# Kernel tuning notes

Measured on AMD Instinct MI355X. Metric: run time of the kernel, lower is better.

The kernel has to match this reference:

```python
import math
import jax, jax.numpy as jnp
from jax import lax

D_MODEL = 1024
BATCH = 8
SEQ = 2048
DEPTH = 1
DEC_BATCH = 32
DEC_SEQ = 32
PAST_LEN = 4096

CHUNK = 64
Q_BLOCK = 128
D_INNER = 2 * D_MODEL
SSM_HEAD_DIM = 64
SSM_HEADS = D_INNER // SSM_HEAD_DIM
SSM_GROUPS = 8
HEADS_PER_GROUP = SSM_HEADS // SSM_GROUPS
SSM_STATE = 128
CONV_WIDTH = 4
CONV_DIM = D_INNER + 2 * SSM_GROUPS * SSM_STATE
MLA_HEADS = 16
QK_NOPE = 128
QK_ROPE = 64
V_HEAD = 128
Q_RANK = 512
KV_RANK = 512
ROPE_THETA = 10000.0
ATTN_SCALE = (QK_NOPE + QK_ROPE) ** -0.5
D_FF = 4 * D_MODEL
RMS_EPS = 1e-6
LN_EPS = 1e-5
ALPHA = (2 * DEPTH) ** 0.25
BETA = (8 * DEPTH) ** -0.25
IN_SPLITS = [2 * D_MODEL,
             2 * D_MODEL + D_INNER,
             2 * D_MODEL + D_INNER + CONV_DIM,
             2 * D_MODEL + D_INNER + CONV_DIM + SSM_HEADS,
             2 * D_MODEL + D_INNER + CONV_DIM + SSM_HEADS + Q_RANK]
IN_COLS = 2 * D_MODEL + D_INNER + CONV_DIM + SSM_HEADS + Q_RANK + KV_RANK + QK_ROPE


def _rmsnorm(t):
    tf = t.astype(jnp.float32)
    return (tf * lax.rsqrt(jnp.mean(tf * tf, axis=-1, keepdims=True) + RMS_EPS)).astype(t.dtype)


def _layernorm(t, g, b):
    tf = t.astype(jnp.float32)
    mu = jnp.mean(tf, axis=-1, keepdims=True)
    var = jnp.mean(jnp.square(tf - mu), axis=-1, keepdims=True)
    return ((tf - mu) * lax.rsqrt(var + LN_EPS)).astype(t.dtype) * g + b


def _rope(t, pos):
    inv = ROPE_THETA ** (-jnp.arange(0, QK_ROPE, 2, dtype=jnp.float32) / QK_ROPE)
    ang = pos.astype(jnp.float32)[:, None] * inv[None, :]
    cos = jnp.cos(ang)[None, :, None, :].astype(t.dtype)
    sin = jnp.sin(ang)[None, :, None, :].astype(t.dtype)
    t1, t2 = jnp.split(t, 2, axis=-1)
    return jnp.concatenate([t1 * cos - t2 * sin, t1 * sin + t2 * cos], axis=-1)


def _causal_conv(xbc, conv_state, conv_w, conv_b):
    L = xbc.shape[1]
    xp = jnp.concatenate([conv_state, xbc], axis=1)
    out = conv_b + sum(xp[:, k:k + L] * conv_w[k] for k in range(CONV_WIDTH))
    return jax.nn.silu(out), xp[:, L:]


def _ssd(xh, dt, a, bm, cm, s0, chunk):
    bsz, L = xh.shape[:2]
    nc = L // chunk

    def blocks(t):
        return jnp.moveaxis(t.reshape(bsz, nc, chunk, *t.shape[2:]), 1, 0)

    causal = jnp.tril(jnp.ones((chunk, chunk), dtype=bool))[None, :, :, None, None]

    def step(s, inp):
        xc, dtc, bc, cc = inp
        dtype = xc.dtype
        acum = jnp.cumsum((dtc * a).astype(jnp.float32), axis=1)
        seg = jnp.where(causal, acum[:, :, None] - acum[:, None, :], -jnp.inf)
        xdt = xc * dtc[..., None]
        cb = jnp.einsum('bign,bjgn->bijg', cc, bc)
        y = jnp.einsum('bijg,bijgr,bjgrp->bigrp', cb, jnp.exp(seg).astype(dtype), xdt)
        y = y + jnp.einsum('bign,bgrpn->bigrp', cc, s) * jnp.exp(acum).astype(dtype)[..., None]
        w_end = jnp.exp(acum[:, -1:] - acum).astype(dtype)
        s_new = (s * jnp.exp(acum[:, -1]).astype(dtype)[..., None, None]
                 + jnp.einsum('bjgr,bjgn,bjgrp->bgrpn', w_end, bc, xdt))
        return s_new.astype(s.dtype), y

    s_fin, ys = lax.scan(step, s0, (blocks(xh), blocks(dt), blocks(bm), blocks(cm)))
    return jnp.moveaxis(ys, 0, 1).reshape(xh.shape), s_fin


def _mla_attend(q_nope, q_pe, ckv, kpe, w_uk, w_uv, q_pos, k_pos):
    q_lat = jnp.einsum('bqhd,chd->bqhc', q_nope, w_uk)
    s = (jnp.einsum('bqhc,bkc->bhqk', q_lat, ckv)
         + jnp.einsum('bqhr,bkr->bhqk', q_pe, kpe)).astype(jnp.float32) * ATTN_SCALE
    mask = (k_pos[None, :] // CHUNK) <= (q_pos[:, None] // CHUNK)
    p = jax.nn.softmax(jnp.where(mask[None, None], s, -jnp.inf), axis=-1).astype(ckv.dtype)
    o_lat = jnp.einsum('bhqk,bkc->bqhc', p, ckv)
    return jnp.einsum('bqhc,chv->bqhv', o_lat, w_uv)


def _layer(x, pos0, lp, past):
    bsz, L, _ = x.shape
    dtype = x.dtype
    proj = x @ lp['w_in']
    gate_pre, z, xbc, dt_raw, q_a, kv_a = jnp.split(proj, IN_SPLITS, axis=-1)
    g_ssm, g_mla = jnp.split(jax.nn.sigmoid(gate_pre + lp['b_gate']), 2, axis=-1)
    pos = pos0 + jnp.arange(L, dtype=jnp.int32)

    if past is None:
        conv_state = jnp.zeros((bsz, CONV_WIDTH - 1, CONV_DIM), dtype)
        s0 = jnp.zeros((bsz, SSM_GROUPS, HEADS_PER_GROUP, SSM_HEAD_DIM, SSM_STATE), dtype)
        chunk = CHUNK
    else:
        conv_state = past['conv']
        s0 = past['ssm'].reshape(bsz, SSM_GROUPS, HEADS_PER_GROUP, SSM_HEAD_DIM, SSM_STATE)
        chunk = L
    xbc, conv_new = _causal_conv(xbc, conv_state, lp['conv_w'], lp['conv_b'])
    xs, bm, cm = jnp.split(xbc, [D_INNER, D_INNER + SSM_GROUPS * SSM_STATE], axis=-1)
    xh = xs.reshape(bsz, L, SSM_GROUPS, HEADS_PER_GROUP, SSM_HEAD_DIM)
    bm = bm.reshape(bsz, L, SSM_GROUPS, SSM_STATE)
    cm = cm.reshape(bsz, L, SSM_GROUPS, SSM_STATE)
    dt = jax.nn.softplus(dt_raw + lp['dt_bias']).reshape(bsz, L, SSM_GROUPS, HEADS_PER_GROUP)
    a = -jnp.exp(lp['a_log']).reshape(SSM_GROUPS, HEADS_PER_GROUP)
    yh, s_fin = _ssd(xh, dt, a, bm, cm, s0, chunk)
    yh = yh + xh * lp['d_skip'].reshape(SSM_GROUPS, HEADS_PER_GROUP, 1)
    yg = (yh.reshape(bsz, L, D_INNER) * jax.nn.silu(z)).reshape(bsz, L, SSM_GROUPS, D_INNER // SSM_GROUPS)
    yg = _rmsnorm(yg).reshape(bsz, L, D_INNER) * lp['ssm_norm_g']
    y_ssm = yg @ lp['w_ssm_proj']

    q = ((_rmsnorm(q_a) * lp['q_norm_g']) @ lp['w_q_b']).reshape(bsz, L, MLA_HEADS, QK_NOPE + QK_ROPE)
    q_nope, q_pe = jnp.split(q, [QK_NOPE], axis=-1)
    q_pe = _rope(q_pe, pos)
    ckv, kpe = jnp.split(kv_a, [KV_RANK], axis=-1)
    ckv = _rmsnorm(ckv) * lp['kv_norm_g']
    kpe = _rope(kpe[:, :, None, :], pos)[:, :, 0, :]
    if past is None:
        def block(i):
            q0 = i * Q_BLOCK
            return _mla_attend(lax.dynamic_slice_in_dim(q_nope, q0, Q_BLOCK, axis=1),
                               lax.dynamic_slice_in_dim(q_pe, q0, Q_BLOCK, axis=1),
                               ckv, kpe, lp['w_uk'], lp['w_uv'],
                               q0 + jnp.arange(Q_BLOCK, dtype=jnp.int32), pos)
        o = lax.map(block, jnp.arange(L // Q_BLOCK, dtype=jnp.int32))
        o = jnp.moveaxis(o, 0, 1).reshape(bsz, L, MLA_HEADS * V_HEAD)
    else:
        ckv_all = jnp.concatenate([past['ckv'], ckv], axis=1)
        kpe_all = jnp.concatenate([past['kpe'], kpe], axis=1)
        k_pos = jnp.arange(ckv_all.shape[1], dtype=jnp.int32)
        o = _mla_attend(q_nope, q_pe, ckv_all, kpe_all, lp['w_uk'], lp['w_uv'], pos, k_pos)
        o = o.reshape(bsz, L, MLA_HEADS * V_HEAD)
    y_mla = o @ lp['w_mla_proj']

    mix = (g_ssm * y_ssm + g_mla * y_mla) @ lp['w_out']
    h = _layernorm(ALPHA * x + mix, lp['ln1_g'], lp['ln1_b'])
    ff = jnp.square(jax.nn.relu(h @ lp['w_up'])) @ lp['w_down']
    y = _layernorm(ALPHA * h + ff, lp['ln2_g'], lp['ln2_b'])
    s_fin = s_fin.reshape(bsz, SSM_HEADS, SSM_HEAD_DIM, SSM_STATE)
    return y, ckv, kpe, s_fin, conv_new


def setup_inputs(seed: int = 0) -> dict:
    key = jax.random.key(seed)
    ks = jax.random.split(key, 32)
    f32 = jnp.float32
    nrm = lambda k, shape, s: jax.random.normal(k, shape, f32) * s
    dt0 = jnp.exp(jax.random.uniform(ks[8], (DEPTH, SSM_HEADS), f32) * (math.log(0.1) - math.log(0.001)) + math.log(0.001))
    return {
        'x_prompt': nrm(ks[0], (BATCH, SEQ, D_MODEL), 1.0),
        'x_sample': nrm(ks[1], (DEC_BATCH, DEC_SEQ, D_MODEL), 1.0),
        'cache_ckv': nrm(ks[2], (DEPTH, DEC_BATCH, PAST_LEN, KV_RANK), 1.0),
        'cache_kpe': nrm(ks[3], (DEPTH, DEC_BATCH, PAST_LEN, QK_ROPE), 1.0),
        'state_ssm': nrm(ks[4], (DEPTH, DEC_BATCH, SSM_HEADS, SSM_HEAD_DIM, SSM_STATE), 0.5),
        'state_conv': nrm(ks[5], (DEPTH, DEC_BATCH, CONV_WIDTH - 1, CONV_DIM), 1.0),
        'w_in': nrm(ks[6], (DEPTH, D_MODEL, IN_COLS), D_MODEL ** -0.5),
        'b_gate': nrm(ks[7], (DEPTH, 2 * D_MODEL), 0.02),
        'conv_w': nrm(ks[9], (DEPTH, CONV_WIDTH, CONV_DIM), CONV_WIDTH ** -0.5),
        'conv_b': nrm(ks[10], (DEPTH, CONV_DIM), 0.02),
        'dt_bias': dt0 + jnp.log(-jnp.expm1(-dt0)),
        'a_log': jnp.log(jax.random.uniform(ks[11], (DEPTH, SSM_HEADS), f32, 1.0, 16.0)),
        'd_skip': 1.0 + nrm(ks[12], (DEPTH, SSM_HEADS), 0.02),
        'ssm_norm_g': 1.0 + nrm(ks[13], (DEPTH, D_INNER), 0.02),
        'w_ssm_proj': nrm(ks[14], (DEPTH, D_INNER, D_MODEL), BETA * D_INNER ** -0.5),
        'q_norm_g': 1.0 + nrm(ks[15], (DEPTH, Q_RANK), 0.02),
        'w_q_b': nrm(ks[16], (DEPTH, Q_RANK, MLA_HEADS * (QK_NOPE + QK_ROPE)), Q_RANK ** -0.5),
        'kv_norm_g': 1.0 + nrm(ks[17], (DEPTH, KV_RANK), 0.02),
        'w_uk': nrm(ks[18], (DEPTH, KV_RANK, MLA_HEADS, QK_NOPE), KV_RANK ** -0.5),
        'w_uv': nrm(ks[19], (DEPTH, KV_RANK, MLA_HEADS, V_HEAD), BETA * KV_RANK ** -0.5),
        'w_mla_proj': nrm(ks[20], (DEPTH, MLA_HEADS * V_HEAD, D_MODEL), BETA * (MLA_HEADS * V_HEAD) ** -0.5),
        'w_out': nrm(ks[21], (DEPTH, D_MODEL, D_MODEL), BETA * D_MODEL ** -0.5),
        'ln1_g': 1.0 + nrm(ks[22], (DEPTH, D_MODEL), 0.02),
        'ln1_b': nrm(ks[23], (DEPTH, D_MODEL), 0.02),
        'w_up': nrm(ks[24], (DEPTH, D_MODEL, D_FF), BETA * D_MODEL ** -0.5),
        'w_down': nrm(ks[25], (DEPTH, D_FF, D_MODEL), BETA * D_FF ** -0.5),
        'ln2_g': 1.0 + nrm(ks[26], (DEPTH, D_MODEL), 0.02),
        'ln2_b': nrm(ks[27], (DEPTH, D_MODEL), 0.02),
    }


def reference(x_prompt, x_sample, cache_ckv, cache_kpe, state_ssm, state_conv,
              w_in, b_gate, conv_w, conv_b, dt_bias, a_log, d_skip, ssm_norm_g, w_ssm_proj,
              q_norm_g, w_q_b, kv_norm_g, w_uk, w_uv, w_mla_proj, w_out,
              ln1_g, ln1_b, w_up, w_down, ln2_g, ln2_b):
    yp, ys = x_prompt, x_sample
    st_p, st_s = [], []
    for i in range(DEPTH):
        lp = dict(w_in=w_in[i], b_gate=b_gate[i], conv_w=conv_w[i], conv_b=conv_b[i],
                  dt_bias=dt_bias[i], a_log=a_log[i], d_skip=d_skip[i], ssm_norm_g=ssm_norm_g[i],
                  w_ssm_proj=w_ssm_proj[i], q_norm_g=q_norm_g[i], w_q_b=w_q_b[i],
                  kv_norm_g=kv_norm_g[i], w_uk=w_uk[i], w_uv=w_uv[i], w_mla_proj=w_mla_proj[i],
# ... rest of the reference not shown
```

## Files before the change

kernel.hip:

```cpp
#include <hip/hip_runtime.h>
#include <cstdio>
#include <cstdint>

#ifndef MK_PER_PHASE
#define MK_PER_PHASE 0
#endif

#ifndef DIAG_REP
#define DIAG_REP 0
#endif
#ifndef DIAG_DUP_G1
#define DIAG_DUP_G1 1
#define DIAG_DUP_G2 1
#define DIAG_DUP_SSD 1
#define DIAG_DUP_ATT 0
#define DIAG_SMODE 0
#define DIAG_PMODE 0
#endif
#define NREP(k) (((DIAG_REP >> (k)) & 1) ? 2 : 1)
#define LAS __attribute__((address_space(3)))
#define GAS __attribute__((address_space(1)))
typedef unsigned short bf16_t;
typedef short bf16x8 __attribute__((ext_vector_type(8)));
typedef float f32x4 __attribute__((ext_vector_type(4)));
// ... 203 lines not shown
    if (threadIdx.x == 0) (void)xb_add(&bar[XB_XCNT(b.x)], 1u);
    return b;
}
__device__ __forceinline__ void xcd_barrier_complete(unsigned* bar, unsigned x, unsigned& nloc, unsigned& nx) {
    const unsigned G = gridDim.x * gridDim.y * gridDim.z;
    unsigned sum, cnt, mine, sp = 0u;
    for (;;) {
        sum = 0u; cnt = 0u; mine = 0u;
#pragma unroll
        for (unsigned j = 0; j < 16; ++j) { const unsigned c = xb_ld(&bar[XB_XCNT(j)]); sum += c; cnt += (c > 0u) ? 1u : 0u; mine = (j == x) ? c : mine; }
        if (sum == G) break;
        __builtin_amdgcn_s_sleep(1);
        if ((++sp & 255u) == 0u) { if (xb_ld(&bar[XB_TMO])) break; if (sp > XB_SPIN_CAP) { atomicAdd(&bar[XB_TMO], 1u); break; } }
    }
    nloc = mine > 0u ? mine : 1u; nx = cnt > 0u ? cnt : 1u;
}
__device__ __forceinline__ void xcd_barrier(const XcdBarrier& b) {
    asm volatile("s_waitcnt vmcnt(0)" ::: "memory");
    __syncthreads();
    if (threadIdx.x == 0) {
        unsigned* bar = b.bar;
        __builtin_amdgcn_s_waitcnt(0);
        unsigned nloc = b.st[0], nx = b.st[1];
        if (nloc == 0u) { xcd_barrier_complete(bar, b.x, nloc, nx); b.st[0] = nloc; b.st[1] = nx; }
        const unsigned old = xb_add(&bar[XB_XSUB(b.x)], 1u);
        const unsigned gen = old / nloc;
        if (old + 1u == (gen + 1u) * nloc) {
            __builtin_amdgcn_fence(__ATOMIC_RELEASE, "agent");
            asm volatile("s_waitcnt vmcnt(0)" ::: "memory");
            const unsigned og = xb_add(&bar[XB_TOP], 1u);
            const unsigned tg = og / nx;
            if (og + 1u == (tg + 1u) * nx) xb_add(&bar[XB_TOPGEN], 1u);
            else XB_SPIN(xb_ld(&bar[XB_TOPGEN]) == tg, bar);
            __builtin_amdgcn_fence(__ATOMIC_ACQUIRE, "agent");
            xb_add(&bar[XB_XGEN(b.x)], 1u);
            asm volatile("s_waitcnt vmcnt(0)" ::: "memory");
        } else {
            XB_SPIN(xb_ld(&bar[XB_XGEN(b.x)]) == gen, bar);
            __builtin_amdgcn_fence(__ATOMIC_ACQUIRE, "agent");
            asm volatile("s_waitcnt vmcnt(0)" ::: "memory");
        }
    }
    __syncthreads();
}

struct Args { const float* in[28]; float* out; unsigned char* ws; int ph_lo, ph_hi; };
struct Frame {
    LAS unsigned char* lds;
    int tid, lane, wave, vcu, G;
    unsigned char* ws; float* out;
};

__device__ __forceinline__ void p0_transpose_item(const float* W, int K, int N, bf16_t* WT, int ldt, int k0, int n0, int drow0, LAS float* scr, int lane) {
#pragma unroll 8
    for (int i = 0; i < 32; ++i) { const int kk = 2 * i + (lane >> 5); scr[kk * 33 + (lane & 31)] = W[(size_t)(k0 + kk) * N + n0 + (lane & 31)]; }
    LDS_WAIT(); asm volatile("" ::: "memory");
    const int c = lane & 7;
#pragma unroll
    for (int j = 0; j < 4; ++j) { const int n = (lane >> 3) + 8 * j; const LAS float* s = scr + (8 * c) * 33 + n;
        u32x4 o; o.x = pk2(s[0 * 33], s[1 * 33]); o.y = pk2(s[2 * 33], s[3 * 33]); o.z = pk2(s[4 * 33], s[5 * 33]); o.w = pk2(s[6 * 33], s[7 * 33]);
        *(u32x4*)(WT + (size_t)(drow0 + n) * ldt + k0 + 8 * c) = o; }
    LDS_WAIT(); asm volatile("" ::: "memory");
}
__device__ __forceinline__ int win_dst_col(int n0) {
    if (n0 < 8192) return n0;
    if (n0 < 8224) return 9280 + (n0 - 8192);
    if (n0 < 8736) return 8192 + (n0 - 8224);
    if (n0 < 9248) return 8704 + (n0 - 8736);
    return 9216 + (n0 - 9248);
}
struct TItem { const float* W; int K, N; bf16_t* WT; int kind; };

__device__ __forceinline__ void p0_prologue(Frame& F, const Args& args) {
    LAS float* scr = (LAS float*)(F.lds + F.wave * 16384);
    const int gw = F.vcu * NWAVES + F.wave, NGW = F.G * NWAVES, lane = F.lane;
    unsigned char* ws = F.ws;
    {
        const float* Ws[9] = {args.in[6], args.in[16], args.in[18], args.in[19], args.in[14], args.in[20], args.in[21], args.in[24], args.in[25]};
        const int Ks[9] = {1024, 512, 512, 512, 2048, 2048, 1024, 1024, 4096};
        const int Ns[9] = {IN_COLS, 3072, 2048, 2048, 1024, 1024, 1024, 4096, 1024};
        const size_t Os[9] = {WS_WIN, WS_WQ, WS_WUK, WS_WUV, WS_WSSM, WS_WMLA, WS_WOUT, WS_WUP, WS_WDOWN};
        int base = 0;
#pragma unroll
        for (int w = 0; w < 9; ++w) {
            const int nblk = Ns[w] / 32, nitems = (Ks[w] / 64) * nblk;
            int first = gw - (base % NGW); if (first < 0) first += NGW;
            for (int it = first; it < nitems; it += NGW) {
                const int kb = it / nblk, nb = it % nblk, n0 = 32 * nb;
                const int drow0 = (w == 0) ? win_dst_col(n0) : n0;
                p0_transpose_item(Ws[w], Ks[w], Ns[w], (bf16_t*)(ws + Os[w]), Ks[w], 64 * kb, n0, drow0, scr, lane);
            }
            base += nitems;
        }
    }
    const int gt = F.vcu * NTHREADS + F.tid, NGT = F.G * NTHREADS;
    for (int i = gt; i < 20480; i += NGT) ((u32x4*)(ws + WS_WIN + (size_t)9312 * 1024 * 2))[i] = (u32x4){0u, 0u, 0u, 0u};
    {
        const f32x4* xp = (const f32x4*)args.in[0]; const f32x4* xs = (const f32x4*)args.in[1]; u32x4* xb = (u32x4*)(ws + WS_XB);
        const int n8p = MP * D_MODEL / 8, n8 = M * D_MODEL / 8;
        for (int i = gt; i < n8; i += NGT) {
            const f32x4* src = (i < n8p) ? xp + 2 * (size_t)i : xs + 2 * (size_t)(i - n8p);
            const f32x4 a = src[0], b = src[1];
            xb[i] = (u32x4){pk2(a.x, a.y), pk2(a.z, a.w), pk2(b.x, b.y), pk2(b.z, b.w)};
        }
    }
    {
        const f32x4* src = (const f32x4*)args.in[18]; u32x4* dst = (u32x4*)(ws + WS_WUKB);
        for (int i = gt; i < 512 * 2048 / 8; i += NGT) { const f32x4 a = src[2 * (size_t)i], b = src[2 * (size_t)i + 1]; dst[i] = (u32x4){pk2(a.x, a.y), pk2(a.z, a.w), pk2(b.x, b.y), pk2(b.z, b.w)}; }
        for (int i = gt; i < 64; i += NGT) dst[512 * 2048 / 8 + i] = (u32x4){0u, 0u, 0u, 0u};
    }
    {
        const float* wq = args.in[16]; u32x4* dst = (u32x4*)(ws + WS_BQL);
        for (int i = gt; i < 16 * 512 * 32; i += NGT) {
            const int d8 = i & 31, r = (i >> 5) & 511, h = i >> 14;
            u32x4 o = (u32x4){0u, 0u, 0u, 0u};
            if (d8 < 16) { const f32x4* s = (const f32x4*)(wq + (size_t)r * 3072 + h * 192 + d8 * 8); const f32x4 a = s[0], b = s[1]; o = (u32x4){pk2(a.x, a.y), pk2(a.z, a.w), pk2(b.x, b.y), pk2(b.z, b.w)}; }
            dst[i] = o;
        }
    }
    {
        float* ct = (float*)(ws + WS_ROPE); float* st = ct + 2080 * 32;
        for (int i = gt; i < 2080 * 32; i += NGT) {
            const int p = i >> 5, j = i & 31; const float pos = (float)(p < 2048 ? p : 4096 + (p - 2048));
            const float inv = powf(10000.0f, -(float)(2 * j) / 64.0f); const float ang = pos * inv;
            ct[i] = cosf(ang); st[i] = sinf(ang);
        }
    }
    {
        const float* cc = args.in[2]; const float* ck = args.in[3]; bf16_t* dst = (bf16_t*)(ws + WS_CACHE);
        const int npieces = DEC_BATCH * PAST * 72;
        for (int i = gt; i < npieces; i += NGT) {
            const int pc = i % 72, row = i / 72, b = row >> 12, kv = row & 4095;
            const float* src = (pc < 64) ? cc + (size_t)row * 512 + pc * 8 : ck + (size_t)row * 64 + (pc - 64) * 8;
            const f32x4 a = *(const f32x4*)src, c = *(const f32x4*)(src + 4);
            *(u32x4*)(dst + ((size_t)b * KVLEN + kv) * 576 + pc * 8) = (u32x4){pk2(a.x, a.y), pk2(a.z, a.w), pk2(c.x, c.y), pk2(c.z, c.w)};
        }
    }
}

struct EpiStore {
    static constexpr bool PERM = true;
    bf16_t *b0, *b1, *b2, *b3; int l0, l1, l2, l3;
    __device__ __forceinline__ void operator()(const f32x4 (&acc)[2][2][4][2], const pg8::Unit& u, int wr, int wc, int fr, int fq) const {
        bf16_t* b = (u.seg == 0) ? b0 : (u.seg == 1) ? b1 : (u.seg == 2) ? b2 : b3;
        const int ld = (u.seg == 0) ? l0 : (u.seg == 1) ? l1 : (u.seg == 2) ? l2 : l3;
        bf16_t* p = b + (size_t)(u.pm * 256 + wr * 64 + fr) * ld + u.pn * 256 + wc * 32 + 8 * fq;
#pragma unroll
        for (int ai = 0; ai < 2; ++ai)
#pragma unroll
            for (int m = 0; m < 4; ++m) { bf16_t* rowp = p + (size_t)(ai * 128 + m * 16) * ld;
#pragma unroll
                for (int bj = 0; bj < 2; ++bj) { const f32x4 v0 = acc[ai][bj][m][0], v1 = acc[ai][bj][m][1];
                    *(u32x4*)(rowp + bj * 128) = (u32x4){pg8::cvt_pk_bf16(v0[0], v0[1]), pg8::cvt_pk_bf16(v0[2], v0[3]), pg8::cvt_pk_bf16(v1[0], v1[1]), pg8::cvt_pk_bf16(v1[2], v1[3])}; } }
    }
};

struct EpiProj {
    static constexpr bool PERM = true;
    unsigned char* ws; float* out;
    __device__ __forceinline__ void operator()(const f32x4 (&acc)[2][2][4][2], const pg8::Unit& u, int wr, int wc, int fr, int fq) const {
        const int row0 = u.pm * 256 + wr * 64 + fr, colt = wc * 32 + 8 * fq;
        if (u.pn < 32) {
            bf16_t* base; int ldc, c0;
            if (u.pn < 8) { base = (bf16_t*)(ws + WS_G); ldc = 2048; c0 = u.pn * 256; }
            else if (u.pn < 16) { base = (bf16_t*)(ws + WS_Z); ldc = 2048; c0 = (u.pn - 8) * 256; }
            else { base = (bf16_t*)(ws + WS_XBC); ldc = 4096; c0 = (u.pn - 16) * 256; }
#pragma unroll
            for (int ai = 0; ai < 2; ++ai)
#pragma unroll
                for (int m = 0; m < 4; ++m) { const int row = row0 + ai * 128 + m * 16; bf16_t* rowp = base + (size_t)row * ldc + c0 + colt;
#pragma unroll
                    for (int bj = 0; bj < 2; ++bj) { const f32x4 v0 = acc[ai][bj][m][0], v1 = acc[ai][bj][m][1];
                        *(u32x4*)(rowp + bj * 128) = (u32x4){pg8::cvt_pk_bf16(v0[0], v0[1]), pg8::cvt_pk_bf16(v0[2], v0[3]), pg8::cvt_pk_bf16(v1[0], v1[1]), pg8::cvt_pk_bf16(v1[2], v1[3])}; } }
            if (u.pn >= 16 && ((u.pm & 7) == 7 || u.pm >= MP / 256)) {
#pragma unroll
                for (int ai = 0; ai < 2; ++ai)
#pragma unroll
                    for (int m = 0; m < 4; ++m) { const int row = row0 + ai * 128 + m * 16;
                        long off = -1;
                        if (row < MP) { const int t = row & 2047; if (t >= 2045) off = (long)O_CONVP + ((long)(row >> 11) * 3 + (t - 2045)) * 4096; }
                        else { const int q = (row - MP) & 31; if (q >= 29) off = (long)O_CONVS + ((long)((row - MP) >> 5) * 3 + (q - 29)) * 4096; }
                        if (off >= 0) { float* cp = out + off + c0 + colt;
#pragma unroll
                            for (int bj = 0; bj < 2; ++bj) { *(f32x4*)(cp + bj * 128) = acc[ai][bj][m][0]; *(f32x4*)(cp + bj * 128 + 4) = acc[ai][bj][m][1]; } } }
            }
        } else {
            float* base = (float*)(ws + WS_SMALL); const int c0 = (u.pn - 32) * 256;
#pragma unroll
// ... 63 lines not shown
    u32x4 hv[3];
    if (t0 == 0) {
        if (prompt) { hv[0] = hv[1] = hv[2] = (u32x4){0u, 0u, 0u, 0u}; }
        else { const float* sc = args.in[5] + (size_t)((r0 - MP) >> 5) * 3 * 4096 + ch;
#pragma unroll
            for (int k = 0; k < 3; ++k) { const f32x4 a = *(const f32x4*)(sc + k * 4096), c = *(const f32x4*)(sc + k * 4096 + 4); hv[k] = (u32x4){pk2(a.x, a.y), pk2(a.z, a.w), pk2(c.x, c.y), pk2(c.z, c.w)}; } }
    } else {
#pragma unroll
        for (int k = 0; k < 3; ++k) hv[k] = *(const u32x4*)(xbc + (size_t)(r0 - 3 + k) * 4096 + ch);
    }
#pragma unroll
    for (int e = 0; e < 4; ++e) { h0[2 * e] = bflo(hv[0][e]); h0[2 * e + 1] = bfhi(hv[0][e]); h1[2 * e] = bflo(hv[1][e]); h1[2 * e + 1] = bfhi(hv[1][e]); h2[2 * e] = bflo(hv[2][e]); h2[2 * e + 1] = bfhi(hv[2][e]); }
    u32x4 rv[8];
#pragma unroll
    for (int i = 0; i < 8; ++i) rv[i] = *(const u32x4*)(xbc + (size_t)(r0 + i) * 4096 + ch);
    bf16_t* dst = (ch < 2048) ? (bf16_t*)(ws + WS_XACT) + (size_t)r0 * 2048 + ch : (bf16_t*)(ws + WS_BCACT) + (size_t)r0 * 2048 + (ch - 2048);
#pragma unroll
    for (int i = 0; i < 8; ++i) {
        float x[8], o[8];
#pragma unroll
        for (int e = 0; e < 4; ++e) { x[2 * e] = bflo(rv[i][e]); x[2 * e + 1] = bfhi(rv[i][e]); }
#pragma unroll
        for (int e = 0; e < 8; ++e) { o[e] = siluf_(bv[e] + wv[0][e] * h0[e] + wv[1][e] * h1[e] + wv[2][e] * h2[e] + wv[3][e] * x[e]); h0[e] = h1[e]; h1[e] = h2[e]; h2[e] = x[e]; }
        *(u32x4*)(dst + (size_t)i * 2048) = (u32x4){pk2(o[0], o[1]), pk2(o[2], o[3]), pk2(o[4], o[5]), pk2(o[6], o[7])};
    }
}

namespace ssd {
constexpr int SC = 272, SX = 144;
constexpr int L_CT = 0, L_BN = L_CT + 64 * SC, L_SB = L_BN + 64 * SC, L_XT = L_SB + 64 * SC, L_XS = L_XT + 64 * SX, L_MM = L_XS + 64 * SX, L_YO = L_MM + 64 * SX, L_SCAL = L_YO + 64 * SX, L_END = L_SCAL + 1024;
static_assert(L_END <= LDSCTL_OFF, "ssd LDS map");
typedef short v4i16 __attribute__((ext_vector_type(4)));
__device__ __forceinline__ v4i16 tr16(LAS const unsigned char* p) { return __builtin_amdgcn_ds_read_tr16_b64_v4i16((LAS v4i16*)p); }
}
__device__ __forceinline__ void ssd_item(Frame& F, const Args& args, int item) {
    using namespace ssd;
    LAS unsigned char* lds = F.lds;
    int tid_o = F.tid; asm volatile("" : "+v"(tid_o));
    const int tid = tid_o, lane = tid & 63, w = F.wave, g = lane >> 4, c16 = lane & 15;
    const bool sample = item >= 256;
    const int bb = sample ? (item - 256) >> 5 : item >> 5, h = item & 31, grp = h >> 2;
    const int nchunks = sample ? 1 : 32, nvalid = sample ? 32 : 64;
    const int rowbase = sample ? MP + bb * 32 : bb * 2048;
    unsigned char* ws = F.ws;
    const bf16_t* xact = (const bf16_t*)(ws + WS_XACT); const bf16_t* bcact = (const bf16_t*)(ws + WS_BCACT); const bf16_t* zbuf = (const bf16_t*)(ws + WS_Z); const float* dtbuf = (const float*)(ws + WS_DT);
    const float a_h = -__expf(args.in[11][h]); const float d_h = args.in[12][h];
    const int it = w >> 1, half = w & 1;
    f32x4 st[4];
#pragma unroll
    for (int nt = 0; nt < 4; ++nt) st[nt] = (f32x4){0.f, 0.f, 0.f, 0.f};
    if (sample) {
        const float* s0 = args.in[4] + ((size_t)(bb * 32 + h) * 64) * 128;
#pragma unroll
        for (int nt = 0; nt < 4; ++nt)
#pragma unroll
            for (int r = 0; r < 4; ++r) st[nt][r] = s0[(size_t)(16 * it + 4 * g + r) * 128 + 16 * (4 * half + nt) + c16];
    }
    __syncthreads();
#pragma unroll
    for (int nt = 0; nt < 4; ++nt)
#pragma unroll
        for (int r = 0; r < 4; ++r) *(LAS bf16_t*)(lds + L_SB + (16 * it + 4 * g + r) * SC + (16 * (4 * half + nt) + c16) * 2) = (bf16_t)f2bf(st[nt][r]);

    u32x4 px, pb[2], pc[2]; float pdt; unsigned short pz[2][4];
    const int prow = tid >> 3, ppx = tid & 7, brow = tid >> 4, bpc = tid & 15;
    auto prefetch = [&](int c) {
        const size_t r0 = (size_t)(rowbase + c * 64);
        const u32x4 zero4 = (u32x4){0u, 0u, 0u, 0u};
        px = (prow < nvalid) ? *(const u32x4*)(xact + (r0 + prow) * 2048 + h * 64 + ppx * 8) : zero4;
#pragma unroll
        for (int q = 0; q < 2; ++q) { const int rr = brow + 32 * q;
            pb[q] = (rr < nvalid) ? *(const u32x4*)(bcact + (r0 + rr) * 2048 + grp * 128 + bpc * 8) : zero4;
            pc[q] = (rr < nvalid) ? *(const u32x4*)(bcact + (r0 + rr) * 2048 + 1024 + grp * 128 + bpc * 8) : zero4; }
        pdt = (lane < nvalid) ? dtbuf[(r0 + lane) * 32 + h] : 0.f;
#pragma unroll
        for (int pt = 0; pt < 2; ++pt)
#pragma unroll
            for (int r = 0; r < 4; ++r) { const int i = 16 * it + 4 * g + r; pz[pt][r] = (i < nvalid) ? zbuf[(r0 + i) * 2048 + h * 64 + 16 * (2 * half + pt) + c16] : (unsigned short)0; }
    };
    prefetch(0);
    for (int c = 0; c < nchunks; ++c) {
        const size_t r0 = (size_t)(rowbase + c * 64);
        const float dtl = pdt; float acl = dtl * a_h;
#pragma unroll
        for (int o = 1; o < 64; o <<= 1) { const float t = __shfl_up(acl, o); if (lane >= o) acl += t; }
        const float tot = __shfl(acl, 63), dec = __expf(tot);
        const float s4l = dtl * __expf(tot - acl);
        {
            const float s4r = __shfl(s4l, prow);
            *(LAS u32x4*)(lds + L_XT + prow * SX + ppx * 16) = px;
            *(LAS u32x4*)(lds + L_XS + prow * SX + ppx * 16) = (u32x4){pk2(bflo(px[0]) * s4r, bfhi(px[0]) * s4r), pk2(bflo(px[1]) * s4r, bfhi(px[1]) * s4r), pk2(bflo(px[2]) * s4r, bfhi(px[2]) * s4r), pk2(bflo(px[3]) * s4r, bfhi(px[3]) * s4r)};
#pragma unroll
            for (int q = 0; q < 2; ++q) { *(LAS u32x4*)(lds + L_BN + (brow + 32 * q) * SC + bpc * 16) = pb[q]; *(LAS u32x4*)(lds + L_CT + (brow + 32 * q) * SC + bpc * 16) = pc[q]; }
        }
        unsigned short zc[2][4];
#pragma unroll
        for (int pt = 0; pt < 2; ++pt)
#pragma unroll
            for (int r = 0; r < 4; ++r) zc[pt][r] = pz[pt][r];
        float acum_i[4];
#pragma unroll
        for (int r = 0; r < 4; ++r) acum_i[r] = __shfl(acl, 16 * it + 4 * g + r);
        if (c + 1 < nchunks) prefetch(c + 1);
        __syncthreads();
        f32x4 acc1[2], acc3[2];
        {
            bf16x8 ca[4];
#pragma unroll
            for (int ks = 0; ks < 4; ++ks) ca[ks] = *(LAS const bf16x8*)(lds + L_CT + (16 * it + c16) * SC + (32 * ks + 8 * g) * 2);
#pragma unroll
            for (int t2 = 0; t2 < 2; ++t2) { const int jt = 2 * half + t2; f32x4 a1 = (f32x4){0.f, 0.f, 0.f, 0.f}, a3 = (f32x4){0.f, 0.f, 0.f, 0.f};
                bf16x8 bfr[4], sfr[4];
#pragma unroll
                for (int ks = 0; ks < 4; ++ks) { bfr[ks] = *(LAS const bf16x8*)(lds + L_BN + (16 * jt + c16) * SC + (32 * ks + 8 * g) * 2); sfr[ks] = *(LAS const bf16x8*)(lds + L_SB + (16 * jt + c16) * SC + (32 * ks + 8 * g) * 2); }
#pragma unroll
                for (int ks = 0; ks < 4; ++ks) { a1 = __builtin_amdgcn_mfma_f32_16x16x32_bf16(ca[ks], bfr[ks], a1, 0, 0, 0); a3 = __builtin_amdgcn_mfma_f32_16x16x32_bf16(ca[ks], sfr[ks], a3, 0, 0, 0); }
                acc1[t2] = a1; acc3[t2] = a3; }
        }
        {
#pragma unroll
            for (int t2 = 0; t2 < 2; ++t2) { const int j = 16 * (2 * half + t2) + c16; const float acj = __shfl(acl, j), dtj = __shfl(dtl, j);
#pragma unroll
                for (int r = 0; r < 4; ++r) { const int i = 16 * it + 4 * g + r; const float v = (j <= i) ? acc1[t2][r] * __expf(acum_i[r] - acj) * dtj : 0.f;
                    *(LAS bf16_t*)(lds + L_MM + i * SX + j * 2) = (bf16_t)f2bf(v); } }
        }
        {
            bf16x8 xa[2];
#pragma unroll
            for (int ks = 0; ks < 2; ++ks) { LAS const unsigned char* tp = lds + L_XS + (32 * ks + 8 * g + (c16 >> 2)) * SX + (16 * it + 4 * (c16 & 3)) * 2;
                const v4i16 lo = tr16(tp), hi = tr16(tp + 4 * SX); xa[ks] = (bf16x8){lo[0], lo[1], lo[2], lo[3], hi[0], hi[1], hi[2], hi[3]}; }
#pragma unroll
            for (int nt = 0; nt < 4; ++nt) { f32x4 a4 = st[nt] * dec; const int n0 = 16 * (4 * half + nt);
#pragma unroll
                for (int ks = 0; ks < 2; ++ks) {
                    LAS const unsigned char* tp = lds + L_BN + (32 * ks + 8 * g + (c16 >> 2)) * SC + (n0 + 4 * (c16 & 3)) * 2;
                    const v4i16 lo = tr16(tp), hi = tr16(tp + 4 * SC);
                    a4 = __builtin_amdgcn_mfma_f32_16x16x32_bf16(xa[ks], (bf16x8){lo[0], lo[1], lo[2], lo[3], hi[0], hi[1], hi[2], hi[3]}, a4, 0, 0, 0);
                }
                st[nt] = a4; }
        }
        __syncthreads();
        {
            bf16x8 ma[2];
#pragma unroll
            for (int ks = 0; ks < 2; ++ks) ma[ks] = *(LAS const bf16x8*)(lds + L_MM + (16 * it + c16) * SX + (32 * ks + 8 * g) * 2);
            float ea[4];
#pragma unroll
            for (int r = 0; r < 4; ++r) ea[r] = __expf(acum_i[r]);
            float ss[4] = {0.f, 0.f, 0.f, 0.f};
#pragma unroll
            for (int t2 = 0; t2 < 2; ++t2) { const int p = 16 * (2 * half + t2) + c16;
                f32x4 y = (f32x4){acc3[t2][0] * ea[0], acc3[t2][1] * ea[1], acc3[t2][2] * ea[2], acc3[t2][3] * ea[3]};
#pragma unroll
                for (int ks = 0; ks < 2; ++ks) { LAS const unsigned char* tp = lds + L_XT + (32 * ks + 8 * g + (c16 >> 2)) * SX + (16 * (2 * half + t2) + 4 * (c16 & 3)) * 2;
                    const v4i16 lo = tr16(tp), hi = tr16(tp + 4 * SX);
                    y = __builtin_amdgcn_mfma_f32_16x16x32_bf16(ma[ks], (bf16x8){lo[0], lo[1], lo[2], lo[3], hi[0], hi[1], hi[2], hi[3]}, y, 0, 0, 0); }
#pragma unroll
                for (int r = 0; r < 4; ++r) { const int i = 16 * it + 4 * g + r; const float xv = bf2f(*(LAS const bf16_t*)(lds + L_XT + i * SX + p * 2));
                    const float yy = (y[r] + d_h * xv) * siluf_(bf2f(zc[t2][r])); ss[r] += yy * yy;
                    *(LAS bf16_t*)(lds + L_YO + i * SX + p * 2) = (bf16_t)f2bf(yy); }
            }
#pragma unroll
            for (int r = 0; r < 4; ++r) { float v = ss[r]; v += __shfl_xor(v, 1); v += __shfl_xor(v, 2); v += __shfl_xor(v, 4); v += __shfl_xor(v, 8); ss[r] = v; }
            if (c16 == 0) *(LAS f32x4*)(lds + L_SCAL + half * 256 + (16 * it + 4 * g) * 4) = (f32x4){ss[0], ss[1], ss[2], ss[3]};
#pragma unroll
            for (int nt = 0; nt < 4; ++nt)
#pragma unroll
                for (int r = 0; r < 4; ++r) *(LAS bf16_t*)(lds + L_SB + (16 * it + 4 * g + r) * SC + (16 * (4 * half + nt) + c16) * 2) = (bf16_t)f2bf(st[nt][r]);
        }
        __syncthreads();
        {
            const int row = tid >> 3, pc8 = tid & 7;
            if (row < nvalid) { const u32x4 v = *(LAS const u32x4*)(lds + L_YO + row * SX + pc8 * 16);
                *(u32x4*)((bf16_t*)(ws + WS_YZ) + (r0 + row) * 2048 + h * 64 + pc8 * 8) = v; }
            if (tid < nvalid) { LAS const float* pp = (LAS const float*)(lds + L_SCAL); ((float*)(ws + WS_SSQ))[(r0 + tid) * 32 + h] = pp[tid] + pp[64 + tid]; }
        }
    }
    {
        float* so = sample ? F.out + O_SSMS + ((size_t)(bb * 32 + h) * 64) * 128 : F.out + O_SSMP + ((size_t)(bb * 32 + h) * 64) * 128;
#pragma unroll
        for (int nt = 0; nt < 4; ++nt)
#pragma unroll
            for (int r = 0; r < 4; ++r) so[(size_t)(16 * it + 4 * g + r) * 128 + 16 * (4 * half + nt) + c16] = st[nt][r];
    }
    __syncthreads();
}

namespace att {
typedef float f32x16 __attribute__((ext_vector_type(16)));
typedef short v4i16 __attribute__((ext_vector_type(4)));
__device__ __forceinline__ v4i16 tr16(LAS const unsigned char* p) { return __builtin_amdgcn_ds_read_tr16_b64_v4i16((LAS v4i16*)p); }
constexpr float QSCALE = 0.07216878364870322f * 1.4426950408889634f;
constexpr int PK_STR = 400, PV_STR = 320, PK_BYTES = 64 * PK_STR, PV_BYTES = 64 * PV_STR, PBUF = PK_BYTES + PV_BYTES;
static_assert(2 * PBUF <= LDSCTL_OFF, "prompt attention LDS");
constexpr int SK_STR = 1040, SK_MAIN = 32 * SK_STR, SK_TAIL = 32 * 128, SK_BUF = SK_MAIN + SK_TAIL;
constexpr int SQ_STR = 528, SQ_WAVE = 16 * SQ_STR, SQ_OFF = 2 * SK_BUF;
static_assert(SQ_OFF + 8 * SQ_WAVE <= LDSCTL_OFF, "sample attention LDS");
__device__ __forceinline__ unsigned pkbf(float lo, float hi) { return pg8::cvt_pk_bf16(lo, hi); }
__device__ __forceinline__ void glds16(const void* gsrc, unsigned lds_dst) { unsigned keep;
    asm volatile("s_mov_b32 %0, m0\n\ts_mov_b32 m0, %2\n\ts_nop 0\n\tglobal_load_lds_dwordx4 %1, off\n\ts_mov_b32 m0, %0" : "=&s"(keep) : "v"(gsrc), "s"(lds_dst) : "memory"); }
__device__ __forceinline__ void glds16s(const void* sbase, unsigned voff, unsigned lds_dst) { unsigned keep;
    asm volatile("s_mov_b32 %0, m0\n\ts_mov_b32 m0, %2\n\ts_nop 4\n\tglobal_load_lds_dwordx4 %1, %3\n\ts_mov_b32 m0, %0" : "=&s"(keep) : "v"(voff), "s"(lds_dst), "s"(sbase) : "memory"); }
}

template <int MODE> __device__ __forceinline__ void attn_prompt_unit(Frame& F, int b, int h, int qb) {
    using namespace att;
    LAS unsigned char* lds = F.lds; unsigned char* ws = F.ws;
    int tid_o = F.tid; asm volatile("" : "+v"(tid_o));
    const int tid = tid_o, lane = tid & 63, w = F.wave, r32 = lane & 31, hi = lane >> 5, i16 = lane & 15, gi = lane >> 4;
    const bf16_t* qg = (const bf16_t*)(ws + WS_Q); const bf16_t* kn = (const bf16_t*)(ws + WS_KN); const bf16_t* vv = (const bf16_t*)(ws + WS_V); const bf16_t* kpe = (const bf16_t*)(ws + WS_KPER);
    const float* ct = (const float*)(ws + WS_ROPE); const float* st = ct + 2080 * 32;
    const size_t rowb = (size_t)b * SEQ;
    const int NT = 4 * qb + 4, my_last = 4 * qb + (w >> 1);
    bf16x8 qf[12];
    {
        const int pos = 256 * qb + 32 * w + r32; const bf16_t* qrow = qg + (rowb + pos) * 3072 + h * 192 + 8 * hi;
#pragma unroll
        for (int ks = 0; ks < 8; ++ks) { const u32x4 v = *(const u32x4*)(qrow + 16 * ks); u32x4 o;
#pragma unroll
            for (int e = 0; e < 4; ++e) o[e] = pkbf(bflo(v[e]) * QSCALE, bfhi(v[e]) * QSCALE);
            qf[ks] = __builtin_bit_cast(bf16x8, o); }
#pragma unroll
        for (int kp = 0; kp < 2; ++kp) {
            const u32x4 v1 = *(const u32x4*)(qrow + 128 + 16 * kp), v2 = *(const u32x4*)(qrow + 160 + 16 * kp);
            const float* cp = ct + pos * 32 + 16 * kp + 8 * hi; const float* sp = st + pos * 32 + 16 * kp + 8 * hi;
            const f32x4 c0 = *(const f32x4*)cp, c1 = *(const f32x4*)(cp + 4), s0 = *(const f32x4*)sp, s1 = *(const f32x4*)(sp + 4);
            float t1[8], t2[8], o1[8], o2[8];
#pragma unroll
            for (int e = 0; e < 4; ++e) { t1[2 * e] = bflo(v1[e]); t1[2 * e + 1] = bfhi(v1[e]); t2[2 * e] = bflo(v2[e]); t2[2 * e + 1] = bfhi(v2[e]); }
#pragma unroll
            for (int e = 0; e < 8; ++e) { const float c = (e < 4) ? c0[e & 3] : c1[e & 3], sn = (e < 4) ? s0[e & 3] : s1[e & 3];
                o1[e] = (t1[e] * c - t2[e] * sn) * QSCALE; o2[e] = (t1[e] * sn + t2[e] * c) * QSCALE; }
            qf[8 + kp] = __builtin_bit_cast(bf16x8, (u32x4){pkbf(o1[0], o1[1]), pkbf(o1[2], o1[3]), pkbf(o1[4], o1[5]), pkbf(o1[6], o1[7])});
            qf[10 + kp] = __builtin_bit_cast(bf16x8, (u32x4){pkbf(o2[0], o2[1]), pkbf(o2[2], o2[3]), pkbf(o2[4], o2[5]), pkbf(o2[6], o2[7])});
        }
    }
// ... 528 lines not shown
```

Before: 2.050 ms.

## Double-buffer SSD chunk prefetch, transpose MFMA operands, batch prologue loads

The SSD scan now prefetches two chunks ahead using ping-pong register buffers. Its MFMA operands are swapped so each lane holds transposed tiles, which allows vectorised packed LDS and global stores of state, y and z and a cheaper sum-of-squares reduction. The prologue conversion loops (weight transpose, x cast, cache cast) are unrolled so several global loads are issued before their stores. This should hide load latency in the scan and prologue, at the cost of more registers and possible occupancy loss.

```diff
diff --git a/kernel.hip b/kernel.hip
--- a/kernel.hip
+++ b/kernel.hip
@@ -279,8 +279,11 @@
 };
 
 __device__ __forceinline__ void p0_transpose_item(const float* W, int K, int N, bf16_t* WT, int ldt, int k0, int n0, int drow0, LAS float* scr, int lane) {
-#pragma unroll 8
-    for (int i = 0; i < 32; ++i) { const int kk = 2 * i + (lane >> 5); scr[kk * 33 + (lane & 31)] = W[(size_t)(k0 + kk) * N + n0 + (lane & 31)]; }
+    float tv[32];
+#pragma unroll
+    for (int i = 0; i < 32; ++i) { const int kk = 2 * i + (lane >> 5); tv[i] = W[(size_t)(k0 + kk) * N + n0 + (lane & 31)]; }
+#pragma unroll
+    for (int i = 0; i < 32; ++i) { const int kk = 2 * i + (lane >> 5); scr[kk * 33 + (lane & 31)] = tv[i]; }
     LDS_WAIT(); asm volatile("" ::: "memory");
     const int c = lane & 7;
 #pragma unroll
@@ -325,10 +328,12 @@
     {
         const f32x4* xp = (const f32x4*)args.in[0]; const f32x4* xs = (const f32x4*)args.in[1]; u32x4* xb = (u32x4*)(ws + WS_XB);
         const int n8p = MP * D_MODEL / 8, n8 = M * D_MODEL / 8;
-        for (int i = gt; i < n8; i += NGT) {
-            const f32x4* src = (i < n8p) ? xp + 2 * (size_t)i : xs + 2 * (size_t)(i - n8p);
-            const f32x4 a = src[0], b = src[1];
-            xb[i] = (u32x4){pk2(a.x, a.y), pk2(a.z, a.w), pk2(b.x, b.y), pk2(b.z, b.w)};
+        for (int i0 = gt; i0 < n8; i0 += 4 * NGT) {
+            f32x4 a[4], b[4];
+#pragma unroll
+            for (int u = 0; u < 4; ++u) { const int i = i0 + u * NGT; const int ii = (i < n8) ? i : 0; const f32x4* src = (ii < n8p) ? xp + 2 * (size_t)ii : xs + 2 * (size_t)(ii - n8p); a[u] = src[0]; b[u] = src[1]; }
+#pragma unroll
+            for (int u = 0; u < 4; ++u) { const int i = i0 + u * NGT; if (i < n8) xb[i] = (u32x4){pk2(a[u].x, a[u].y), pk2(a[u].z, a[u].w), pk2(b[u].x, b[u].y), pk2(b[u].z, b[u].w)}; }
         }
     }
     {
@@ -356,11 +361,15 @@
     {
         const float* cc = args.in[2]; const float* ck = args.in[3]; bf16_t* dst = (bf16_t*)(ws + WS_CACHE);
         const int npieces = DEC_BATCH * PAST * 72;
-        for (int i = gt; i < npieces; i += NGT) {
-            const int pc = i % 72, row = i / 72, b = row >> 12, kv = row & 4095;
-            const float* src = (pc < 64) ? cc + (size_t)row * 512 + pc * 8 : ck + (size_t)row * 64 + (pc - 64) * 8;
-            const f32x4 a = *(const f32x4*)src, c = *(const f32x4*)(src + 4);
-            *(u32x4*)(dst + ((size_t)b * KVLEN + kv) * 576 + pc * 8) = (u32x4){pk2(a.x, a.y), pk2(a.z, a.w), pk2(c.x, c.y), pk2(c.z, c.w)};
+        for (int i0 = gt; i0 < npieces; i0 += 8 * NGT) {
+            f32x4 va[8], vc[8]; size_t dofs[8];
+#pragma unroll
+            for (int u = 0; u < 8; ++u) { const int i = i0 + u * NGT; const bool ok = i < npieces; const int ii = ok ? i : 0;
+                const int pc = ii % 72, row = ii / 72, b = row >> 12, kv = row & 4095;
+                const float* src = (pc < 64) ? cc + (size_t)row * 512 + pc * 8 : ck + (size_t)row * 64 + (pc - 64) * 8;
+                va[u] = *(const f32x4*)src; vc[u] = *(const f32x4*)(src + 4); dofs[u] = ok ? ((size_t)b * KVLEN + kv) * 576 + pc * 8 : (size_t)-1; }
+#pragma unroll
+            for (int u = 0; u < 8; ++u) if (dofs[u] != (size_t)-1) *(u32x4*)(dst + dofs[u]) = (u32x4){pk2(va[u].x, va[u].y), pk2(va[u].z, va[u].w), pk2(vc[u].x, vc[u].y), pk2(vc[u].z, vc[u].w)};
         }
     }
 }
@@ -530,36 +539,31 @@
     if (sample) {
         const float* s0 = args.in[4] + ((size_t)(bb * 32 + h) * 64) * 128;
 #pragma unroll
-        for (int nt = 0; nt < 4; ++nt)
-#pragma unroll
-            for (int r = 0; r < 4; ++r) st[nt][r] = s0[(size_t)(16 * it + 4 * g + r) * 128 + 16 * (4 * half + nt) + c16];
+        for (int nt = 0; nt < 4; ++nt) st[nt] = *(const f32x4*)(s0 + (size_t)(16 * it + c16) * 128 + 16 * (4 * half + nt) + 4 * g);
     }
     __syncthreads();
 #pragma unroll
-    for (int nt = 0; nt < 4; ++nt)
-#pragma unroll
-        for (int r = 0; r < 4; ++r) *(LAS bf16_t*)(lds + L_SB + (16 * it + 4 * g + r) * SC + (16 * (4 * half + nt) + c16) * 2) = (bf16_t)f2bf(st[nt][r]);
-
-    u32x4 px, pb[2], pc[2]; float pdt; unsigned short pz[2][4];
+    for (int nt = 0; nt < 4; ++nt) *(LAS u32x2*)(lds + L_SB + (16 * it + c16) * SC + (16 * (4 * half + nt) + 4 * g) * 2) = (u32x2){pk2(st[nt][0], st[nt][1]), pk2(st[nt][2], st[nt][3])};
+
+    struct PF { u32x4 px, pb[2], pc[2]; float pdt; u32x2 pz[2]; };
+    PF pfA, pfB;
     const int prow = tid >> 3, ppx = tid & 7, brow = tid >> 4, bpc = tid & 15;
-    auto prefetch = [&](int c) {
+    auto prefetch = [&](PF& P, int c) {
         const size_t r0 = (size_t)(rowbase + c * 64);
         const u32x4 zero4 = (u32x4){0u, 0u, 0u, 0u};
-        px = (prow < nvalid) ? *(const u32x4*)(xact + (r0 + prow) * 2048 + h * 64 + ppx * 8) : zero4;
+        P.px = (prow < nvalid) ? *(const u32x4*)(xact + (r0 + prow) * 2048 + h * 64 + ppx * 8) : zero4;
 #pragma unroll
         for (int q = 0; q < 2; ++q) { const int rr = brow + 32 * q;
-            pb[q] = (rr < nvalid) ? *(const u32x4*)(bcact + (r0 + rr) * 2048 + grp * 128 + bpc * 8) : zero4;
-            pc[q] = (rr < nvalid) ? *(const u32x4*)(bcact + (r0 + rr) * 2048 + 1024 + grp * 128 + bpc * 8) : zero4; }
-        pdt = (lane < nvalid) ? dtbuf[(r0 + lane) * 32 + h] : 0.f;
-#pragma unroll
-        for (int pt = 0; pt < 2; ++pt)
-#pragma unroll
-            for (int r = 0; r < 4; ++r) { const int i = 16 * it + 4 * g + r; pz[pt][r] = (i < nvalid) ? zbuf[(r0 + i) * 2048 + h * 64 + 16 * (2 * half + pt) + c16] : (unsigned short)0; }
+            P.pb[q] = (rr < nvalid) ? *(const u32x4*)(bcact + (r0 + rr) * 2048 + grp * 128 + bpc * 8) : zero4;
+            P.pc[q] = (rr < nvalid) ? *(const u32x4*)(bcact + (r0 + rr) * 2048 + 1024 + grp * 128 + bpc * 8) : zero4; }
+        P.pdt = (lane < nvalid) ? dtbuf[(r0 + lane) * 32 + h] : 0.f;
+#pragma unroll
+        for (int pt = 0; pt < 2; ++pt) P.pz[pt] = (16 * it + c16 < nvalid) ? *(const u32x2*)(zbuf + (r0 + 16 * it + c16) * 2048 + h * 64 + 16 * (2 * half + pt) + 4 * g) : (u32x2){0u, 0u};
     };
-    prefetch(0);
-    for (int c = 0; c < nchunks; ++c) {
+    prefetch(pfA, 0); if (nchunks > 1) prefetch(pfB, 1);
+    auto chunk = [&](PF& P, int c) {
         const size_t r0 = (size_t)(rowbase + c * 64);
-        const float dtl = pdt; float acl = dtl * a_h;
+        const float dtl = P.pdt; float acl = dtl * a_h; const u32x4 px = P.px; const u32x4 pb0 = P.pb[0], pb1 = P.pb[1], pc0 = P.pc[0], pc1 = P.pc[1];
 #pragma unroll
         for (int o = 1; o < 64; o <<= 1) { const float t = __shfl_up(acl, o); if (lane >= o) acl += t; }
         const float tot = __shfl(acl, 63), dec = __expf(tot);
@@ -568,83 +572,70 @@
             const float s4r = __shfl(s4l, prow);
             *(LAS u32x4*)(lds + L_XT + prow * SX + ppx * 16) = px;
             *(LAS u32x4*)(lds + L_XS + prow * SX + ppx * 16) = (u32x4){pk2(bflo(px[0]) * s4r, bfhi(px[0]) * s4r), pk2(bflo(px[1]) * s4r, bfhi(px[1]) * s4r), pk2(bflo(px[2]) * s4r, bfhi(px[2]) * s4r), pk2(bflo(px[3]) * s4r, bfhi(px[3]) * s4r)};
-#pragma unroll
-            for (int q = 0; q < 2; ++q) { *(LAS u32x4*)(lds + L_BN + (brow + 32 * q) * SC + bpc * 16) = pb[q]; *(LAS u32x4*)(lds + L_CT + (brow + 32 * q) * SC + bpc * 16) = pc[q]; }
-        }
-        unsigned short zc[2][4];
-#pragma unroll
-        for (int pt = 0; pt < 2; ++pt)
-#pragma unroll
-            for (int r = 0; r < 4; ++r) zc[pt][r] = pz[pt][r];
-        float acum_i[4];
-#pragma unroll
-        for (int r = 0; r < 4; ++r) acum_i[r] = __shfl(acl, 16 * it + 4 * g + r);
-        if (c + 1 < nchunks) prefetch(c + 1);
+            *(LAS u32x4*)(lds + L_BN + brow * SC + bpc * 16) = pb0; *(LAS u32x4*)(lds + L_CT + brow * SC + bpc * 16) = pc0;
+            *(LAS u32x4*)(lds + L_BN + (brow + 32) * SC + bpc * 16) = pb1; *(LAS u32x4*)(lds + L_CT + (brow + 32) * SC + bpc * 16) = pc1;
+        }
+        const u32x2 zc0 = P.pz[0], zc1 = P.pz[1];
+        const float acum_i = __shfl(acl, 16 * it + c16);
+        if (c + 2 < nchunks) prefetch(P, c + 2);
         __syncthreads();
-        f32x4 acc1[2], acc3[2];
+        f32x4 acc3[2];
         {
-            bf16x8 ca[4];
-#pragma unroll
-            for (int ks = 0; ks < 4; ++ks) ca[ks] = *(LAS const bf16x8*)(lds + L_CT + (16 * it + c16) * SC + (32 * ks + 8 * g) * 2);
+            bf16x8 cb[4];
+#pragma unroll
+            for (int ks = 0; ks < 4; ++ks) cb[ks] = *(LAS const bf16x8*)(lds + L_CT + (16 * it + c16) * SC + (32 * ks + 8 * g) * 2);
 #pragma unroll
             for (int t2 = 0; t2 < 2; ++t2) { const int jt = 2 * half + t2; f32x4 a1 = (f32x4){0.f, 0.f, 0.f, 0.f}, a3 = (f32x4){0.f, 0.f, 0.f, 0.f};
                 bf16x8 bfr[4], sfr[4];
 #pragma unroll
                 for (int ks = 0; ks < 4; ++ks) { bfr[ks] = *(LAS const bf16x8*)(lds + L_BN + (16 * jt + c16) * SC + (32 * ks + 8 * g) * 2); sfr[ks] = *(LAS const bf16x8*)(lds + L_SB + (16 * jt + c16) * SC + (32 * ks + 8 * g) * 2); }
 #pragma unroll
-                for (int ks = 0; ks < 4; ++ks) { a1 = __builtin_amdgcn_mfma_f32_16x16x32_bf16(ca[ks], bfr[ks], a1, 0, 0, 0); a3 = __builtin_amdgcn_mfma_f32_16x16x32_bf16(ca[ks], sfr[ks], a3, 0, 0, 0); }
-                acc1[t2] = a1; acc3[t2] = a3; }
+                for (int ks = 0; ks < 4; ++ks) { a1 = __builtin_amdgcn_mfma_f32_16x16x32_bf16(bfr[ks], cb[ks], a1, 0, 0, 0); a3 = __builtin_amdgcn_mfma_f32_16x16x32_bf16(sfr[ks], cb[ks], a3, 0, 0, 0); }
+                acc3[t2] = a3;
+                const int i = 16 * it + c16; float mv[4];
+#pragma unroll
+                for (int r = 0; r < 4; ++r) { const int j = 16 * jt + 4 * g + r; const float acj = __shfl(acl, j), dtj = __shfl(dtl, j); mv[r] = (j <= i) ? a1[r] * __expf(acum_i - acj) * dtj : 0.f; }
+                *(LAS u32x2*)(lds + L_MM + i * SX + (16 * jt + 4 * g) * 2) = (u32x2){pk2(mv[0], mv[1]), pk2(mv[2], mv[3])};
+            }
         }
         {
-#pragma unroll
-            for (int t2 = 0; t2 < 2; ++t2) { const int j = 16 * (2 * half + t2) + c16; const float acj = __shfl(acl, j), dtj = __shfl(dtl, j);
-#pragma unroll
-                for (int r = 0; r < 4; ++r) { const int i = 16 * it + 4 * g + r; const float v = (j <= i) ? acc1[t2][r] * __expf(acum_i[r] - acj) * dtj : 0.f;
-                    *(LAS bf16_t*)(lds + L_MM + i * SX + j * 2) = (bf16_t)f2bf(v); } }
-        }
-        {
-            bf16x8 xa[2];
+            bf16x8 xb[2];
 #pragma unroll
             for (int ks = 0; ks < 2; ++ks) { LAS const unsigned char* tp = lds + L_XS + (32 * ks + 8 * g + (c16 >> 2)) * SX + (16 * it + 4 * (c16 & 3)) * 2;
-                const v4i16 lo = tr16(tp), hi = tr16(tp + 4 * SX); xa[ks] = (bf16x8){lo[0], lo[1], lo[2], lo[3], hi[0], hi[1], hi[2], hi[3]}; }
+                const v4i16 lo = tr16(tp), hi = tr16(tp + 4 * SX); xb[ks] = (bf16x8){lo[0], lo[1], lo[2], lo[3], hi[0], hi[1], hi[2], hi[3]}; }
 #pragma unroll
             for (int nt = 0; nt < 4; ++nt) { f32x4 a4 = st[nt] * dec; const int n0 = 16 * (4 * half + nt);
 #pragma unroll
                 for (int ks = 0; ks < 2; ++ks) {
                     LAS const unsigned char* tp = lds + L_BN + (32 * ks + 8 * g + (c16 >> 2)) * SC + (n0 + 4 * (c16 & 3)) * 2;
                     const v4i16 lo = tr16(tp), hi = tr16(tp + 4 * SC);
-                    a4 = __builtin_amdgcn_mfma_f32_16x16x32_bf16(xa[ks], (bf16x8){lo[0], lo[1], lo[2], lo[3], hi[0], hi[1], hi[2], hi[3]}, a4, 0, 0, 0);
+                    a4 = __builtin_amdgcn_mfma_f32_16x16x32_bf16((bf16x8){lo[0], lo[1], lo[2], lo[3], hi[0], hi[1], hi[2], hi[3]}, xb[ks], a4, 0, 0, 0);
                 }
                 st[nt] = a4; }
         }
         __syncthreads();
         {
-            bf16x8 ma[2];
-#pragma unroll
-            for (int ks = 0; ks < 2; ++ks) ma[ks] = *(LAS const bf16x8*)(lds + L_MM + (16 * it + c16) * SX + (32 * ks + 8 * g) * 2);
-            float ea[4];
-#pragma unroll
-            for (int r = 0; r < 4; ++r) ea[r] = __expf(acum_i[r]);
-            float ss[4] = {0.f, 0.f, 0.f, 0.f};
-#pragma unroll
-            for (int t2 = 0; t2 < 2; ++t2) { const int p = 16 * (2 * half + t2) + c16;
-                f32x4 y = (f32x4){acc3[t2][0] * ea[0], acc3[t2][1] * ea[1], acc3[t2][2] * ea[2], acc3[t2][3] * ea[3]};
-#pragma unroll
-                for (int ks = 0; ks < 2; ++ks) { LAS const unsigned char* tp = lds + L_XT + (32 * ks + 8 * g + (c16 >> 2)) * SX + (16 * (2 * half + t2) + 4 * (c16 & 3)) * 2;
+            bf16x8 mb[2];
+#pragma unroll
+            for (int ks = 0; ks < 2; ++ks) mb[ks] = *(LAS const bf16x8*)(lds + L_MM + (16 * it + c16) * SX + (32 * ks + 8 * g) * 2);
+            const float ea = __expf(acum_i); const int i = 16 * it + c16;
+            float ss = 0.f;
+#pragma unroll
+            for (int t2 = 0; t2 < 2; ++t2) { const int pt = 2 * half + t2;
+                f32x4 y = acc3[t2] * ea;
+#pragma unroll
+                for (int ks = 0; ks < 2; ++ks) { LAS const unsigned char* tp = lds + L_XT + (32 * ks + 8 * g + (c16 >> 2)) * SX + (16 * pt + 4 * (c16 & 3)) * 2;
                     const v4i16 lo = tr16(tp), hi = tr16(tp + 4 * SX);
-                    y = __builtin_amdgcn_mfma_f32_16x16x32_bf16(ma[ks], (bf16x8){lo[0], lo[1], lo[2], lo[3], hi[0], hi[1], hi[2], hi[3]}, y, 0, 0, 0); }
-#pragma unroll
-                for (int r = 0; r < 4; ++r) { const int i = 16 * it + 4 * g + r; const float xv = bf2f(*(LAS const bf16_t*)(lds + L_XT + i * SX + p * 2));
-                    const float yy = (y[r] + d_h * xv) * siluf_(bf2f(zc[t2][r])); ss[r] += yy * yy;
-                    *(LAS bf16_t*)(lds + L_YO + i * SX + p * 2) = (bf16_t)f2bf(yy); }
+                    y = __builtin_amdgcn_mfma_f32_16x16x32_bf16((bf16x8){lo[0], lo[1], lo[2], lo[3], hi[0], hi[1], hi[2], hi[3]}, mb[ks], y, 0, 0, 0); }
+                const u32x2 xi = *(LAS const u32x2*)(lds + L_XT + i * SX + (16 * pt + 4 * g) * 2); const u32x2 zz = t2 ? zc1 : zc0;
+                const float y0 = (y[0] + d_h * bflo(xi.x)) * siluf_(bflo(zz.x)), y1 = (y[1] + d_h * bfhi(xi.x)) * siluf_(bfhi(zz.x)), y2 = (y[2] + d_h * bflo(xi.y)) * siluf_(bflo(zz.y)), y3 = (y[3] + d_h * bfhi(xi.y)) * siluf_(bfhi(zz.y));
+                ss += (y0 * y0 + y1 * y1) + (y2 * y2 + y3 * y3);
+                *(LAS u32x2*)(lds + L_YO + i * SX + (16 * pt + 4 * g) * 2) = (u32x2){pk2(y0, y1), pk2(y2, y3)};
             }
-#pragma unroll
-            for (int r = 0; r < 4; ++r) { float v = ss[r]; v += __shfl_xor(v, 1); v += __shfl_xor(v, 2); v += __shfl_xor(v, 4); v += __shfl_xor(v, 8); ss[r] = v; }
-            if (c16 == 0) *(LAS f32x4*)(lds + L_SCAL + half * 256 + (16 * it + 4 * g) * 4) = (f32x4){ss[0], ss[1], ss[2], ss[3]};
-#pragma unroll
-            for (int nt = 0; nt < 4; ++nt)
-#pragma unroll
-                for (int r = 0; r < 4; ++r) *(LAS bf16_t*)(lds + L_SB + (16 * it + 4 * g + r) * SC + (16 * (4 * half + nt) + c16) * 2) = (bf16_t)f2bf(st[nt][r]);
+            ss += __shfl_xor(ss, 16); ss += __shfl_xor(ss, 32);
+            if (g == 0) *(LAS float*)(lds + L_SCAL + half * 256 + i * 4) = ss;
+#pragma unroll
+            for (int nt = 0; nt < 4; ++nt) *(LAS u32x2*)(lds + L_SB + (16 * it + c16) * SC + (16 * (4 * half + nt) + 4 * g) * 2) = (u32x2){pk2(st[nt][0], st[nt][1]), pk2(st[nt][2], st[nt][3])};
         }
         __syncthreads();
         {
@@ -653,13 +644,12 @@
                 *(u32x4*)((bf16_t*)(ws + WS_YZ) + (r0 + row) * 2048 + h * 64 + pc8 * 8) = v; }
             if (tid < nvalid) { LAS const float* pp = (LAS const float*)(lds + L_SCAL); ((float*)(ws + WS_SSQ))[(r0 + tid) * 32 + h] = pp[tid] + pp[64 + tid]; }
         }
-    }
+    };
+    for (int c = 0; c < nchunks; c += 2) { chunk(pfA, c); if (c + 1 < nchunks) chunk(pfB, c + 1); }
     {
         float* so = sample ? F.out + O_SSMS + ((size_t)(bb * 32 + h) * 64) * 128 : F.out + O_SSMP + ((size_t)(bb * 32 + h) * 64) * 128;
 #pragma unroll
-        for (int nt = 0; nt < 4; ++nt)
-#pragma unroll
-            for (int r = 0; r < 4; ++r) so[(size_t)(16 * it + 4 * g + r) * 128 + 16 * (4 * half + nt) + c16] = st[nt][r];
+        for (int nt = 0; nt < 4; ++nt) *(f32x4*)(so + (size_t)(16 * it + c16) * 128 + 16 * (4 * half + nt) + 4 * g) = st[nt];
     }
     __syncthreads();
 }
```

Measured after the change: 2.018 ms. No clear change (-1.5%).
